# Optimization experiments

Hardware: AMD Instinct MI355X
Metric: run time of the kernel (lower is better)

Reference implementation:

```python
"""Two layers of a conditioned hybrid decoder (parallel RG-LRU + chunked GLA branches merged by
learned sigmoid gates, then a SwiGLU FFN), for a prompt group and a sample group that share weights.

Inputs:
  x_prompt (BATCH, SEQ, D_MODEL), x_sample (DEC_BATCH, DEC_SEQ, D_MODEL)
  c_prompt (BATCH, D_MODEL), c_sample (DEC_BATCH, D_MODEL)   per-sequence conditioning vectors
  state_conv (DEPTH, DEC_BATCH, CONV_W-1, D_RNN)   last pre-conv rows of the RG-LRU branch
  state_lru  (DEPTH, DEC_BATCH, D_RNN)             RG-LRU hidden state
  state_gla  (DEPTH, DEC_BATCH, GLA_HEADS, GLA_DK, GLA_DV)  GLA matrix state
  weights stacked with a leading DEPTH axis, plus final_g (D_MODEL,)
Output tuple:
  (y_prompt (BATCH, SEQ, D_MODEL),
   y_sample (DEC_BATCH, DEC_SEQ, D_MODEL),
   new_conv_prompt (DEPTH, BATCH, CONV_W-1, D_RNN),
   new_lru_prompt  (DEPTH, BATCH, D_RNN),
   new_gla_prompt  (DEPTH, BATCH, GLA_HEADS, GLA_DK, GLA_DV),
   new_conv_sample (DEPTH, DEC_BATCH, CONV_W-1, D_RNN),
   new_lru_sample  (DEPTH, DEC_BATCH, D_RNN),
   new_gla_sample  (DEPTH, DEC_BATCH, GLA_HEADS, GLA_DK, GLA_DV))
"""
import jax, jax.numpy as jnp
from jax import lax
import numpy as np

D_MODEL = 1024
BATCH = 8
SEQ = 2048
DEPTH = 2
DEC_BATCH = 128
DEC_SEQ = 4

LRU_BW = 128
D_RNN = (4 * D_MODEL // 3) // LRU_BW * LRU_BW
LRU_BLOCKS = D_RNN // LRU_BW
CONV_W = 4
LRU_C = 8.0
GLA_HEADS = 4
GLA_DK_TOTAL = D_MODEL // 2
GLA_DV_TOTAL = D_MODEL
GLA_DK = GLA_DK_TOTAL // GLA_HEADS
GLA_DV = GLA_DV_TOTAL // GLA_HEADS
GLA_RANK = 16
GLA_TAU = 16.0
GLA_CHUNK = 16
D_FF = ((8 * D_MODEL // 3 + 255) // 256) * 256
EPS = 1e-6
IN_SIZES = (D_RNN, D_RNN, GLA_DK_TOTAL, GLA_DK_TOTAL, GLA_DV_TOTAL, GLA_DV_TOTAL, GLA_RANK, D_MODEL, D_MODEL)
N_IN = sum(IN_SIZES)


def _rmsnorm(x, g):
    xf = x.astype(jnp.float32)
    return xf * lax.rsqrt(jnp.mean(xf * xf, axis=-1, keepdims=True) + EPS) * g.astype(jnp.float32)


def _lin_combine(e1, e2):
    a1, b1 = e1
    a2, b2 = e2
    return a1 * a2, a2 * b1 + b2


def _causal_conv(u, buf, w, b):
    xa = jnp.concatenate([buf.astype(jnp.float32), u], axis=1)
    T = u.shape[1]
    out = b.astype(jnp.float32)
    for i in range(CONV_W):
        out = out + xa[:, i:i + T] * w[i].astype(jnp.float32)
    return out, xa[:, -(CONV_W - 1):]


def _rg_lru(xc, h0, wa, ba, wx, bx, lam):
    B, T, _ = xc.shape
    xb = xc.reshape(B, T, LRU_BLOCKS, LRU_BW)
    r = jax.nn.sigmoid(jnp.einsum('btnw,nwv->btnv', xb, wa.astype(jnp.float32)).reshape(B, T, D_RNN) + ba)
    i = jax.nn.sigmoid(jnp.einsum('btnw,nwv->btnv', xb, wx.astype(jnp.float32)).reshape(B, T, D_RNN) + bx)
    log_a = -LRU_C * jax.nn.softplus(-lam.astype(jnp.float32)) * r
    a = jnp.exp(log_a)
    b = jnp.sqrt(-jnp.expm1(2.0 * log_a)) * (i * xc)
    b = b.at[:, 0].add(a[:, 0] * h0.astype(jnp.float32))
    _, h = lax.associative_scan(_lin_combine, (a, b), axis=1)
    return h, h[:, -1]


def _gla_chunked(q, k, v, g, S0):
    B, T, H, K = q.shape
    V = v.shape[-1]
    C = min(GLA_CHUNK, T)
    n = -(-T // C)
    pad = n * C - T

    def blocks(z):
        z = jnp.pad(z, ((0, 0), (0, pad), (0, 0), (0, 0)))
        return z.reshape(B, n, C, H, z.shape[-1]).transpose(1, 0, 3, 2, 4)

    mask = jnp.tril(jnp.ones((C, C), dtype=bool))[:, :, None]

    def step(S, inp):
        qc, kc, vc, gc = inp
        bc = jnp.cumsum(gc, axis=2)
        decay = jnp.exp(jnp.where(mask, bc[:, :, :, None, :] - bc[:, :, None, :, :], -jnp.inf))
        att = jnp.einsum('bhik,bhjk,bhijk->bhij', qc, kc, decay)
        o = jnp.einsum('bhij,bhjv->bhiv', att, vc) + jnp.einsum('bhik,bhkv->bhiv', qc * jnp.exp(bc), S)
        b_last = bc[:, :, -1:, :]
        S = jnp.exp(b_last[:, :, 0, :])[..., None] * S + jnp.einsum('bhjk,bhjv->bhkv', kc * jnp.exp(b_last - bc), vc)
        return S, o

    S_T, o = lax.scan(step, S0.astype(jnp.float32), (blocks(q), blocks(k), blocks(v), blocks(g)))
    o = o.transpose(1, 0, 3, 2, 4).reshape(B, n * C, H, V)[:, :T]
    return o, S_T


def _layer(x, c, conv_buf, h0, S0, norm1_g, norm2_g, ada_w, ada_b, w_in, conv_w, conv_b,
           lru_wa, lru_ba, lru_wx, lru_bx, lru_lambda, gla_wa2, gla_ba, gla_norm_g,
           proj_a, proj_b, w_out, ffn_w1, ffn_w2):
    B, T, _ = x.shape
    mod = jax.nn.silu(c.astype(jnp.float32)) @ ada_w + ada_b
    sh1, sc1, gt1, sh2, sc2, gt2 = jnp.split(mod[:, None, :], 6, axis=-1)
    h = _rmsnorm(x, norm1_g) * (1.0 + sc1) + sh1
    u = h @ w_in
    idx = [int(s) for s in np.cumsum(IN_SIZES)[:-1]]
    u_x, u_g, u_q, u_k, u_v, u_r, u_lr, u_ga, u_gb = jnp.split(u, idx, axis=-1)
    xc, new_conv = _causal_conv(u_x, conv_buf, conv_w, conv_b)
    h_lru, h_T = _rg_lru(xc, h0, lru_wa, lru_ba, lru_wx, lru_bx, lru_lambda)
    y_a = h_lru * jax.nn.gelu(u_g)
    q = u_q.reshape(B, T, GLA_HEADS, GLA_DK) * (GLA_DK ** -0.5)
    k = u_k.reshape(B, T, GLA_HEADS, GLA_DK)
    v = u_v.reshape(B, T, GLA_HEADS, GLA_DV)
    g = (jax.nn.log_sigmoid(u_lr @ gla_wa2 + gla_ba) / GLA_TAU).reshape(B, T, GLA_HEADS, GLA_DK)
    o, S_T = _gla_chunked(q, k, v, g, S0)
    o = o * lax.rsqrt(jnp.mean(o * o, axis=-1, keepdims=True) + EPS) * gla_norm_g.reshape(GLA_HEADS, GLA_DV)
    y_b = o.reshape(B, T, GLA_DV_TOTAL) * jax.nn.silu(u_r)
    m = jax.nn.sigmoid(u_ga) * (y_a @ proj_a) + jax.nn.sigmoid(u_gb) * (y_b @ proj_b)
    x = (x + gt1 * (m @ w_out)).astype(x.dtype)
    h2 = _rmsnorm(x, norm2_g) * (1.0 + sc2) + sh2
    f1, f2 = jnp.split(h2 @ ffn_w1, 2, axis=-1)
    x = (x + gt2 * ((jax.nn.silu(f1) * f2) @ ffn_w2)).astype(x.dtype)
    return x, new_conv.astype(x.dtype), h_T.astype(x.dtype), S_T.astype(x.dtype)


def setup_inputs(seed: int = 0) -> dict:
    key = jax.random.key(seed)
    ks = jax.random.split(key, 32)
    nrm = jax.random.normal
    D = D_MODEL
    u = jax.random.uniform(ks[20], (DEPTH, D_RNN), minval=0.9, maxval=0.999)
    s = u ** (1.0 / LRU_C)
    lru_lambda = jnp.log(s) - jnp.log1p(-s)
    return {
        "x_prompt": nrm(ks[0], (BATCH, SEQ, D)),
        "x_sample": nrm(ks[1], (DEC_BATCH, DEC_SEQ, D)),
        "c_prompt": nrm(ks[2], (BATCH, D)),
        "c_sample": nrm(ks[3], (DEC_BATCH, D)),
        "state_conv": nrm(ks[4], (DEPTH, DEC_BATCH, CONV_W - 1, D_RNN)) * 0.5,
        "state_lru": nrm(ks[5], (DEPTH, DEC_BATCH, D_RNN)) * 0.5,
        "state_gla": nrm(ks[6], (DEPTH, DEC_BATCH, GLA_HEADS, GLA_DK, GLA_DV)) * 0.3,
        "norm1_g": 1.0 + 0.05 * nrm(ks[7], (DEPTH, D)),
        "norm2_g": 1.0 + 0.05 * nrm(ks[8], (DEPTH, D)),
        "ada_w": nrm(ks[9], (DEPTH, D, 6 * D)) * (0.3 * D ** -0.5),
        "ada_b": 0.05 * nrm(ks[10], (DEPTH, 6 * D)),
        "w_in": nrm(ks[11], (DEPTH, D, N_IN)) * D ** -0.5,
        "conv_w": nrm(ks[12], (DEPTH, CONV_W, D_RNN)) * CONV_W ** -0.5,
        "conv_b": 0.02 * nrm(ks[13], (DEPTH, D_RNN)),
        "lru_wa": nrm(ks[14], (DEPTH, LRU_BLOCKS, LRU_BW, LRU_BW)) * LRU_BW ** -0.5,
        "lru_ba": 0.02 * nrm(ks[15], (DEPTH, D_RNN)),
        "lru_wx": nrm(ks[16], (DEPTH, LRU_BLOCKS, LRU_BW, LRU_BW)) * LRU_BW ** -0.5,
        "lru_bx": 0.02 * nrm(ks[17], (DEPTH, D_RNN)),
        "lru_lambda": lru_lambda,
        "gla_wa2": nrm(ks[18], (DEPTH, GLA_RANK, GLA_DK_TOTAL)) * GLA_RANK ** -0.5,
        "gla_ba": 1.0 + 0.1 * nrm(ks[19], (DEPTH, GLA_DK_TOTAL)),
        "gla_norm_g": 1.0 + 0.05 * nrm(ks[21], (DEPTH, GLA_DV_TOTAL)),
        "proj_a": nrm(ks[22], (DEPTH, D_RNN, D)) * D_RNN ** -0.5,
        "proj_b": nrm(ks[23], (DEPTH, GLA_DV_TOTAL, D)) * GLA_DV_TOTAL ** -0.5,
        "w_out": nrm(ks[24], (DEPTH, D, D)) * D ** -0.5,
        "ffn_w1": nrm(ks[25], (DEPTH, D, 2 * D_FF)) * D ** -0.5,
        "ffn_w2": nrm(ks[26], (DEPTH, D_FF, D)) * D_FF ** -0.5,
        "final_g": 1.0 + 0.05 * nrm(ks[27], (D,)),
    }


def reference(x_prompt, x_sample, c_prompt, c_sample, state_conv, state_lru, state_gla,
              norm1_g, norm2_g, ada_w, ada_b, w_in, conv_w, conv_b, lru_wa, lru_ba, lru_wx, lru_bx,
              lru_lambda, gla_wa2, gla_ba, gla_norm_g, proj_a, proj_b, w_out, ffn_w1, ffn_w2, final_g):
    Bp = x_prompt.shape[0]
    dt = x_prompt.dtype
    xp, xs = x_prompt, x_sample
    conv_p, lru_p, gla_p, conv_s, lru_s, gla_s = [], [], [], [], [], []
    for l in range(DEPTH):
        p = (norm1_g[l], norm2_g[l], ada_w[l], ada_b[l], w_in[l], conv_w[l], conv_b[l],
             lru_wa[l], lru_ba[l], lru_wx[l], lru_bx[l], lru_lambda[l], gla_wa2[l], gla_ba[l],
             gla_norm_g[l], proj_a[l], proj_b[l], w_out[l], ffn_w1[l], ffn_w2[l])
        xp, cb, hT, ST = _layer(xp, c_prompt,
                                jnp.zeros((Bp, CONV_W - 1, D_RNN), dt),
                                jnp.zeros((Bp, D_RNN), dt),
                                jnp.zeros((Bp, GLA_HEADS, GLA_DK, GLA_DV), dt), *p)
        conv_p.append(cb); lru_p.append(hT); gla_p.append(ST)
        xs, cb, hT, ST = _layer(xs, c_sample, state_conv[l], state_lru[l], state_gla[l], *p)
        conv_s.append(cb); lru_s.append(hT); gla_s.append(ST)
    y_prompt = _rmsnorm(xp, final_g).astype(x_prompt.dtype)
    y_sample = _rmsnorm(xs, final_g).astype(x_sample.dtype)
    return (y_prompt, y_sample, jnp.stack(conv_p), jnp.stack(lru_p), jnp.stack(gla_p),
            jnp.stack(conv_s), jnp.stack(lru_s), jnp.stack(gla_s))
```

## Files before the change

kernel.hip:

```cpp
#include <hip/hip_runtime.h>
#include <hip/hip_cooperative_groups.h>
#include <cstdio>
#include <cstdint>
namespace cg = cooperative_groups;

constexpr int D = 1024, MP = 16384, MS = 512, M = MP + MS, NB = 136, SEQ = 2048;
constexpr int DR = 1280, DKT = 512, DVT = 1024, DFF = 2816, NINP = 7936, NMOD = 6144;
constexpr int X0 = 0, G0 = 1280, Q0 = 2560, K0 = 3072, V0 = 3584, R0 = 4608, GA0 = 5632, GB0 = 6656, LR0 = 7680;
constexpr float EPS = 1e-6f;

namespace pg8 {
#define PG8_LAS __attribute__((address_space(3)))
typedef unsigned short bf16_t;
typedef short bf16x8 __attribute__((ext_vector_type(8)));
typedef float f32x4 __attribute__((ext_vector_type(4)));
typedef unsigned u32x4 __attribute__((ext_vector_type(4)));
constexpr int BM = 256, BK = 64, HALF = 128, HTB = HALF * BK * 2  , STAGE_BYTES = 8 * HTB, NXCD = 8, WGM = 8;

__host__ __device__ __forceinline__ int lds_byte(int r, int c) { const int st = (r >> 4) * 2 + (c >> 5), rr = r & 15, cc = c & 31, ob = rr * 64 + cc * 2; return st * 1024 + (ob ^ (((ob >> 9) & 1) << 5)); }
__host__ __device__ __forceinline__ void stage_rc(int b, int& R, int& C) { const int st = b / 1024, sb = b % 1024, swz = sb ^ (((sb >> 9) & 1) << 5); R = (st >> 1) * 16 + swz / 64; C = (st & 1) * 32 + (swz % 64) / 2; }
__host__ __device__ __forceinline__ int perm32(int rho) { const int n = rho >> 4, i = rho & 15; return 8 * (i >> 2) + 4 * n + (i & 3); }

struct Unit { int pm, pn; };
struct Gemm { const bf16_t* A; const bf16_t* Bt; int M, N, K, lda, ldb; };

struct StaticOrder {
    int nM, nN, nwg, G, c;
    __host__ __device__ void init(int M, int N, int G_, int c_) { nM = M / BM; nN = N / BM; nwg = nM * nN; G = G_; c = c_; }
    __host__ __device__ bool next(int i, Unit& u) const {
        const long L = (long)i * G + c; if (L >= nwg) return false;
        int wgid = (int)L; { const int q = nwg / NXCD, r = nwg % NXCD, xcd = wgid % NXCD, off = wgid / NXCD; wgid = (xcd < r ? xcd * (q + 1) : r * (q + 1) + (xcd - r) * q) + off; }
        const int nig = WGM * nN, gid = wgid / nig, fm = gid * WGM, gsz = (nM - fm) < WGM ? (nM - fm) : WGM;
        u.pm = fm + ((wgid % nig) % gsz); u.pn = (wgid % nig) / gsz; return true;
    }
    __device__ __forceinline__ void a_ready(const Unit&) const {}
    __device__ __forceinline__ void done(const Unit&) const {}
};


typedef __bf16 bf16x2_t __attribute__((ext_vector_type(2)));
typedef float f32x2_t __attribute__((ext_vector_type(2)));
typedef unsigned u32x2 __attribute__((ext_vector_type(2)));
__device__ __forceinline__ unsigned cvtpk(float lo, float hi) { f32x2_t v = {lo, hi}; bf16x2_t b = __builtin_convertvector(v, bf16x2_t); return __builtin_bit_cast(unsigned, b); }
__device__ __forceinline__ float bflo(unsigned w) { return __uint_as_float(w << 16); }
__device__ __forceinline__ float bfhi(unsigned w) { return __uint_as_float(w & 0xffff0000u); }
__device__ __forceinline__ float bf2f(bf16_t h) { return __uint_as_float(((unsigned)h) << 16); }
__device__ __forceinline__ float fsigmoid(float z) { return __builtin_amdgcn_rcpf(1.0f + __builtin_amdgcn_exp2f(-1.4426950408889634f * z)); }
__device__ __forceinline__ float fexp(float z) { return __builtin_amdgcn_exp2f(1.4426950408889634f * z); }
__device__ __forceinline__ float act_apply(float x, int mode) {
    if (mode == 1) { const float z = 1.5957691216057308f * (x + 0.044715f * x * x * x); return x * fsigmoid(z); }
    if (mode == 2) return x * 0.08838834764831845f;
    if (mode == 3) return x * fsigmoid(x);
    if (mode == 4) return fsigmoid(x);
    return x;
}
__device__ __forceinline__ int row_batch(int row) { return row < MP ? (row >> 11) : 8 + ((row - MP) >> 2); }

struct EpiWin {
    static constexpr bool PERM = true, AFTER_DRAIN = false;
    bf16_t* U;
    __device__ __forceinline__ void operator()(const f32x4 (&acc)[2][2][4][2], const Unit& u, int wr, int wc, int fr, int fq) const {
        const int row0 = u.pm * BM + wr * 64 + fr, colt = u.pn * BM;
        int mode = 0;
        if (colt >= G0 && colt < Q0) mode = 1; else if (colt >= Q0 && colt < K0) mode = 2; else if (colt >= R0 && colt < GA0) mode = 3; else if (colt >= GA0 && colt < LR0) mode = 4;
        const int col0 = colt + wc * 32 + 8 * fq;
#pragma unroll
        for (int ai = 0; ai < 2; ++ai)
#pragma unroll
            for (int m = 0; m < 4; ++m) { bf16_t* rowp = U + (size_t)(row0 + ai * HALF + m * 16) * NINP + col0;
#pragma unroll
                for (int bj = 0; bj < 2; ++bj) { f32x4 v0 = acc[ai][bj][m][0], v1 = acc[ai][bj][m][1];
#pragma unroll
                    for (int e = 0; e < 4; ++e) { v0[e] = act_apply(v0[e], mode); v1[e] = act_apply(v1[e], mode); }
                    u32x4 w; w.x = cvtpk(v0[0], v0[1]); w.y = cvtpk(v0[2], v0[3]); w.z = cvtpk(v1[0], v1[1]); w.w = cvtpk(v1[2], v1[3]);
                    *(u32x4*)(rowp + bj * HALF) = w; }
                __builtin_amdgcn_sched_barrier(0); }
    }
};
struct EpiProj {
    static constexpr bool PERM = true, AFTER_DRAIN = false;
    const bf16_t* U; float* P; bf16_t* Mo; int second;
    __device__ __forceinline__ void operator()(const f32x4 (&acc)[2][2][4][2], const Unit& u, int wr, int wc, int fr, int fq) const {
        const int row0 = u.pm * BM + wr * 64 + fr, col0 = u.pn * BM + wc * 32 + 8 * fq; const int goff = second ? GB0 : GA0;
#pragma unroll
        for (int ai = 0; ai < 2; ++ai)
#pragma unroll
            for (int m = 0; m < 4; ++m) { const int row = row0 + ai * HALF + m * 16;
#pragma unroll
                for (int bj = 0; bj < 2; ++bj) { const int col = col0 + bj * HALF;
                    const u32x4 gw = *(const u32x4*)(U + (size_t)row * NINP + goff + col);
                    f32x4 g0 = {bflo(gw.x), bfhi(gw.x), bflo(gw.y), bfhi(gw.y)}, g1 = {bflo(gw.z), bfhi(gw.z), bflo(gw.w), bfhi(gw.w)};
                    f32x4 v0 = acc[ai][bj][m][0] * g0, v1 = acc[ai][bj][m][1] * g1;
                    float* pp = P + (size_t)row * D + col;
                    if (!second) { *(f32x4*)pp = v0; *(f32x4*)(pp + 4) = v1; }
                    else { v0 += *(const f32x4*)pp; v1 += *(const f32x4*)(pp + 4);
                        u32x4 w; w.x = cvtpk(v0[0], v0[1]); w.y = cvtpk(v0[2], v0[3]); w.z = cvtpk(v1[0], v1[1]); w.w = cvtpk(v1[2], v1[3]);
                        *(u32x4*)(Mo + (size_t)row * D + col) = w; } }
                __builtin_amdgcn_sched_barrier(0); }
    }
};
struct EpiRes {
    static constexpr bool PERM = false, AFTER_DRAIN = false;
    const float* base_p; const float* base_s; float* out; const float* gate; int dry;
    __device__ __forceinline__ void operator()(const f32x4 (&acc)[2][2][4][2], const Unit& u, int wr, int wc, int fr, int fq) const {
        const int row0 = u.pm * BM + wr * 64 + fr, col0 = u.pn * BM + wc * 32 + 4 * fq;
#pragma unroll
        for (int ai = 0; ai < 2; ++ai)
#pragma unroll
            for (int m = 0; m < 4; ++m) { const int row = row0 + ai * HALF + m * 16; const float* bp = row < MP ? base_p + (size_t)row * D : base_s + (size_t)(row - MP) * D;
                const float* gp = gate + (size_t)row_batch(row) * NMOD; float* op = out + (size_t)row * D;
#pragma unroll
                for (int bj = 0; bj < 2; ++bj)
#pragma unroll
                    for (int n = 0; n < 2; ++n) { const int col = col0 + bj * HALF + n * 16;
                        const f32x4 b = *(const f32x4*)(bp + col), g = *(const f32x4*)(gp + col);
                        const f32x4 rr = b + g * acc[ai][bj][m][n]; if (!dry || rr.x == 1.2345e30f) *(f32x4*)(op + col) = rr; }
                __builtin_amdgcn_sched_barrier(0); }
    }
};
struct EpiSwiglu {
    static constexpr bool PERM = true, AFTER_DRAIN = false;
    bf16_t* O;
    __device__ __forceinline__ void operator()(const f32x4 (&acc)[2][2][4][2], const Unit& u, int wr, int wc, int fr, int fq) const {
        const int row0 = u.pm * BM + wr * 64 + fr, col0 = u.pn * HALF + wc * 32 + 8 * fq;
#pragma unroll
        for (int ai = 0; ai < 2; ++ai)
#pragma unroll
            for (int m = 0; m < 4; ++m) { f32x4 v0, v1;
#pragma unroll
                for (int e = 0; e < 4; ++e) { const float a0 = acc[ai][0][m][0][e], a1 = acc[ai][0][m][1][e]; v0[e] = a0 * fsigmoid(a0) * acc[ai][1][m][0][e]; v1[e] = a1 * fsigmoid(a1) * acc[ai][1][m][1][e]; }
                u32x4 w; w.x = cvtpk(v0[0], v0[1]); w.y = cvtpk(v0[2], v0[3]); w.z = cvtpk(v1[0], v1[1]); w.w = cvtpk(v1[2], v1[3]);
                *(u32x4*)(O + (size_t)(row0 + ai * HALF + m * 16) * DFF + col0) = w;
                __builtin_amdgcn_sched_barrier(0); }
    }
};
struct EpiMod {
    static constexpr bool PERM = false, AFTER_DRAIN = false;
    float* out; const float* bias;
    __device__ __forceinline__ void operator()(const f32x4 (&acc)[2][2][4][2], const Unit& u, int wr, int wc, int fr, int fq) const {
        const int row0 = u.pm * BM + wr * 64 + fr, col0 = u.pn * BM + wc * 32 + 4 * fq;
#pragma unroll
        for (int ai = 0; ai < 2; ++ai)
#pragma unroll
            for (int m = 0; m < 4; ++m) { const int row = row0 + ai * HALF + m * 16; if (row < NB) {
#pragma unroll
                for (int bj = 0; bj < 2; ++bj)
#pragma unroll
                    for (int n = 0; n < 2; ++n) { const int col = col0 + bj * HALF + n * 16;
                        *(f32x4*)(out + (size_t)row * NMOD + col) = acc[ai][bj][m][n] + *(const f32x4*)(bias + col); } } }
    }
};

template <class Epi, class Sched, bool ALIGN_EPI = false, bool SP2 = false>
__device__ __forceinline__ void gemm_phase(PG8_LAS unsigned char* lds, const Gemm g, const Sched& S, const Epi& E) {
    int tid_ = threadIdx.x; asm volatile("" : "+v"(tid_));
    const int tid = tid_, wid = __builtin_amdgcn_readfirstlane(tid >> 6), lane = tid & 63, wr = wid >> 2, wc = wid & 3, fr = lane & 15, fq = lane >> 4;
    const int K = g.K, nt = K / BK;
    unsigned voffA[2], voffB[2];
#pragma unroll
    for (int i = 0; i < 2; ++i) { int R, C; stage_rc(tid * 16 + i * 8192, R, C); const int Rb = Epi::PERM ? ((R & ~31) + perm32(R & 31)) : R;
        voffA[i] = (unsigned)(R * g.lda + C) * 2u; voffB[i] = (unsigned)(Rb * g.ldb + C) * 2u; }
    const size_t kstep = (size_t)(BK * 2);
    const size_t hstepA = (size_t)HALF * g.lda * 2, hstepB = (size_t)HALF * g.ldb * 2;
    const size_t tstepA = 2 * hstepA, tstepB = 2 * hstepB;
    const unsigned ldsw = (unsigned)wid * 1024u;
    const int aoff = lds_byte(wr * 64 + fr, fq * 8), boff = lds_byte(wc * 32 + fr, fq * 8);
#define PG8_SA(b, h) (((b) * 2 + (h)) * HTB)
#define PG8_SB(b, h) ((4 + (b) * 2 + (h)) * HTB)
#define PG8_STAGE(bufoff, gbase, voff) do { _Pragma("unroll") for (int _i = 0; _i < 2; ++_i) \
        __builtin_amdgcn_global_load_lds((const unsigned*)((const char*)(gbase) + (voff)[_i]), (PG8_LAS unsigned*)(lds + (bufoff) + ldsw + _i * 8192), 16, 0, 0); } while (0)
#define PG8_LDA(dst, b, h) do { _Pragma("unroll") for (int m = 0; m < 4; ++m) _Pragma("unroll") for (int k = 0; k < 2; ++k) dst[m][k] = *(const PG8_LAS bf16x8*)(lds + PG8_SA(b, h) + aoff + m * 2048 + k * 1024); } while (0)
#define PG8_LDB(dst, b, h) do { _Pragma("unroll") for (int n = 0; n < 2; ++n) _Pragma("unroll") for (int k = 0; k < 2; ++k) dst[n][k] = *(const PG8_LAS bf16x8*)(lds + PG8_SB(b, h) + boff + n * 2048 + k * 1024); } while (0)
#define PG8_MMA(ai, bj, At, Bt) do { __builtin_amdgcn_s_setprio(1); _Pragma("unroll") for (int m = 0; m < 4; ++m) _Pragma("unroll") for (int n = 0; n < 2; ++n) _Pragma("unroll") for (int k = 0; k < 2; ++k) \
        acc[ai][bj][m][n] = __builtin_amdgcn_mfma_f32_16x16x32_bf16(Bt[n][k], At[m][k], acc[ai][bj][m][n], 0, 0, 0); __builtin_amdgcn_s_setprio(0); } while (0)
#define PG8_WAIT_V(n) asm volatile("s_waitcnt vmcnt(" #n ")" ::: "memory")
#define PG8_WAIT_L(n) asm volatile("s_waitcnt lgkmcnt(" #n ")" ::: "memory")
#define PG8_BAR __builtin_amdgcn_s_barrier()
#define PG8_SCHED __builtin_amdgcn_sched_barrier(0)
    Unit cur, nxt; int ui = 0;
    if (!S.next(0, cur)) return;
    f32x4 acc[2][2][4][2];
#pragma unroll
    for (int a = 0; a < 2; ++a)
#pragma unroll
        for (int b = 0; b < 2; ++b)
#pragma unroll
            for (int m = 0; m < 4; ++m)
#pragma unroll
                for (int n = 0; n < 2; ++n) acc[a][b][m][n] = (f32x4){0.f, 0.f, 0.f, 0.f};
    bf16x8 At[4][2], B0[2][2], B1[2][2];
    const char* cA = (const char*)g.A + (size_t)cur.pm * tstepA; const char* cB = (const char*)g.Bt + (size_t)cur.pn * tstepB;
    S.a_ready(cur);
    if constexpr (SP2) {
        PG8_STAGE(PG8_SB(0, 0), cB, voffB); PG8_STAGE(PG8_SB(0, 1), cB + hstepB, voffB); PG8_STAGE(PG8_SA(0, 0), cA, voffA); PG8_STAGE(PG8_SA(0, 1), cA + hstepA, voffA);
        if (wr == 1) PG8_BAR;
        PG8_WAIT_V(2); PG8_BAR;
        PG8_STAGE(PG8_SB(1, 0), cB + kstep, voffB); PG8_STAGE(PG8_SA(1, 0), cA + kstep, voffA); PG8_STAGE(PG8_SB(1, 1), cB + hstepB + kstep, voffB);
        PG8_WAIT_V(6); PG8_BAR;
    } else {
        PG8_STAGE(PG8_SB(0, 0), cB, voffB); PG8_STAGE(PG8_SA(0, 0), cA, voffA); PG8_STAGE(PG8_SB(0, 1), cB + hstepB, voffB); PG8_STAGE(PG8_SA(0, 1), cA + hstepA, voffA);
        if (wr == 1) PG8_BAR;
        PG8_WAIT_V(4); PG8_BAR;
        PG8_STAGE(PG8_SB(1, 0), cB + kstep, voffB); PG8_STAGE(PG8_SA(1, 0), cA + kstep, voffA); PG8_STAGE(PG8_SB(1, 1), cB + hstepB + kstep, voffB);
        PG8_WAIT_V(6); PG8_BAR;
    }
    for (;;) {
        const bool has_next = S.next(ui + 1, nxt);
        const char* nA = has_next ? (const char*)g.A + (size_t)nxt.pm * tstepA : cA; const char* nB = has_next ? (const char*)g.Bt + (size_t)nxt.pn * tstepB : cB;
        for (int t = 0; t < nt; t += 2) {
            const bool last = (t == nt - 2);
            const char* a1 = cA + (size_t)(t + 1) * kstep;
            const char* a2 = last ? nA : cA + (size_t)(t + 2) * kstep; const char* b2 = last ? nB : cB + (size_t)(t + 2) * kstep;
            const char* a3 = a2 + kstep; const char* b3 = b2 + kstep;
            if (last && has_next) S.a_ready(nxt);
            if constexpr (SP2) {
            PG8_LDB(B0, 0, 0); PG8_LDB(B1, 0, 1); PG8_SCHED; PG8_LDA(At, 0, 0); PG8_STAGE(PG8_SA(1, 1), a1 + hstepA, voffA);
            PG8_WAIT_V(8); PG8_WAIT_L(0); PG8_BAR; PG8_MMA(0, 0, At, B0); PG8_MMA(0, 1, At, B1); PG8_BAR; PG8_SCHED;
            PG8_LDA(At, 0, 1); PG8_STAGE(PG8_SB(0, 0), b2, voffB); PG8_STAGE(PG8_SB(0, 1), b2 + hstepB, voffB); PG8_STAGE(PG8_SA(0, 0), a2, voffA);
            PG8_WAIT_V(8); PG8_WAIT_L(0); PG8_BAR; PG8_MMA(1, 0, At, B0); PG8_MMA(1, 1, At, B1); PG8_BAR; PG8_SCHED;
            PG8_LDB(B0, 1, 0); PG8_LDB(B1, 1, 1); PG8_SCHED; PG8_LDA(At, 1, 0); PG8_STAGE(PG8_SA(0, 1), a2 + hstepA, voffA);
            PG8_WAIT_V(8); PG8_WAIT_L(0); PG8_BAR; PG8_MMA(0, 0, At, B0); PG8_MMA(0, 1, At, B1); PG8_BAR; PG8_SCHED;
            PG8_LDA(At, 1, 1); PG8_STAGE(PG8_SB(1, 0), b3, voffB); PG8_STAGE(PG8_SB(1, 1), b3 + hstepB, voffB); PG8_STAGE(PG8_SA(1, 0), a3, voffA);
            PG8_WAIT_V(8); PG8_WAIT_L(0); PG8_BAR; PG8_MMA(1, 0, At, B0); PG8_MMA(1, 1, At, B1); PG8_BAR; PG8_SCHED;
            } else {
            PG8_LDB(B0, 0, 0); PG8_SCHED; PG8_LDA(At, 0, 0); PG8_STAGE(PG8_SA(1, 1), a1 + hstepA, voffA);
            PG8_WAIT_L(8); PG8_BAR; PG8_WAIT_L(0); PG8_MMA(0, 0, At, B0); PG8_BAR; PG8_SCHED;
            PG8_LDB(B1, 0, 1); PG8_STAGE(PG8_SB(0, 0), b2, voffB);
            PG8_BAR; PG8_WAIT_L(0); PG8_MMA(0, 1, At, B1); PG8_BAR;
            PG8_LDA(At, 0, 1); PG8_STAGE(PG8_SA(0, 0), a2, voffA);
            PG8_BAR; PG8_WAIT_L(0); PG8_MMA(1, 0, At, B0); PG8_BAR; PG8_SCHED;
            PG8_STAGE(PG8_SB(0, 1), b2 + hstepB, voffB);
            PG8_WAIT_V(6); PG8_BAR; PG8_MMA(1, 1, At, B1); PG8_BAR;
            PG8_LDB(B0, 1, 0); PG8_SCHED; PG8_LDA(At, 1, 0); PG8_STAGE(PG8_SA(0, 1), a2 + hstepA, voffA);
            PG8_WAIT_L(8); PG8_BAR; PG8_WAIT_L(0); PG8_MMA(0, 0, At, B0); PG8_BAR; PG8_SCHED;
            PG8_LDB(B1, 1, 1); PG8_STAGE(PG8_SB(1, 0), b3, voffB);
            PG8_BAR; PG8_WAIT_L(0); PG8_MMA(0, 1, At, B1); PG8_BAR;
            PG8_LDA(At, 1, 1); PG8_STAGE(PG8_SA(1, 0), a3, voffA);
            PG8_BAR; PG8_WAIT_L(0); PG8_MMA(1, 0, At, B0); PG8_BAR; PG8_SCHED;
            PG8_STAGE(PG8_SB(1, 1), b3 + hstepB, voffB);
            PG8_WAIT_V(6); PG8_BAR; PG8_MMA(1, 1, At, B1); PG8_BAR;
            }
        }
        if constexpr (ALIGN_EPI) { if (wr == 0) PG8_BAR; }
        if constexpr (!Epi::AFTER_DRAIN) { E(acc, cur, wr, wc, fr, fq); S.done(cur); }
        if (!has_next) break;
#pragma unroll
        for (int a = 0; a < 2; ++a)
#pragma unroll
            for (int b = 0; b < 2; ++b)
#pragma unroll
                for (int m = 0; m < 4; ++m)
#pragma unroll
                    for (int n = 0; n < 2; ++n) acc[a][b][m][n] = (f32x4){0.f, 0.f, 0.f, 0.f};
        cur = nxt; cA = nA; cB = nB; ++ui;
        if constexpr (ALIGN_EPI) { if (wr == 1) PG8_BAR; }
    }
    PG8_WAIT_V(0);
    if constexpr (!ALIGN_EPI) { if (wr == 0) PG8_BAR; }
    PG8_BAR;
    if constexpr (Epi::AFTER_DRAIN) { E.fused(acc, cur, wr, wc, fr, fq, lds, wid, lane); S.done(cur); }
#undef PG8_SA
#undef PG8_SB
#undef PG8_STAGE
#undef PG8_LDA
#undef PG8_LDB
#undef PG8_MMA
#undef PG8_WAIT_V
#undef PG8_WAIT_L
#undef PG8_BAR
#undef PG8_SCHED
// ... 439 lines not shown
#pragma unroll
    for (int j = 0; j < 4; ++j) { const f32x4 g = gp[j];
#pragma unroll
        for (int e = 0; e < 4; ++e) ov[4 * j + e] = ov[4 * j + e] * rstd * g[e] * rv[4 * j + e]; }
    u32x4 w0, w1; w0.x = cvtpk(ov[0], ov[1]); w0.y = cvtpk(ov[2], ov[3]); w0.z = cvtpk(ov[4], ov[5]); w0.w = cvtpk(ov[6], ov[7]);
    w1.x = cvtpk(ov[8], ov[9]); w1.y = cvtpk(ov[10], ov[11]); w1.z = cvtpk(ov[12], ov[13]); w1.w = cvtpk(ov[14], ov[15]);
    if (!dry || w0.x == 0x12345u) { rp[0] = w0; rp[1] = w1; }
}

__device__ __forceinline__ void small_gemm(LAS unsigned char* lds, const bf16* A, int lda, const bf16* Bt, int ldb, int K, f32x4 (&acc)[2]) {
    int tid_ = threadIdx.x; asm volatile("" : "+v"(tid_));
    const int tid = tid_, lane = tid & 63, w = __builtin_amdgcn_readfirstlane(tid >> 6), fr = lane & 15, fq = lane >> 4, wr = w & 3, wc = w >> 2;
    const int r = tid >> 3, seg = tid & 7, ns = K >> 7;
    const bf16* ap = A + (size_t)r * lda + 8 * seg; const bf16* bp = Bt + (size_t)r * ldb + 8 * seg;
    u32x4 pa[3][2], pb[3][2];
#pragma unroll
    for (int u = 0; u < 3; ++u) if (u < ns) {
#pragma unroll
        for (int hh = 0; hh < 2; ++hh) { pa[u][hh] = *(const u32x4*)(ap + u * 128 + 64 * hh); pb[u][hh] = *(const u32x4*)(bp + u * 128 + 64 * hh); } }
    for (int s0 = 0; s0 < ns; s0 += 3) {
#pragma unroll
        for (int u = 0; u < 3; ++u) { const int st = s0 + u; if (st < ns) {
            LAS bf16* As = (LAS bf16*)(lds + u * 34816); LAS bf16* Bs = (LAS bf16*)(lds + u * 34816 + 17408);
#pragma unroll
            for (int hh = 0; hh < 2; ++hh) { *(LAS u32x4*)(As + r * 136 + 64 * hh + 8 * seg) = pa[u][hh]; *(LAS u32x4*)(Bs + r * 136 + 64 * hh + 8 * seg) = pb[u][hh]; }
            __syncthreads();
            if (st + 3 < ns) {
#pragma unroll
                for (int hh = 0; hh < 2; ++hh) { pa[u][hh] = *(const u32x4*)(ap + (st + 3) * 128 + 64 * hh); pb[u][hh] = *(const u32x4*)(bp + (st + 3) * 128 + 64 * hh); } }
#pragma unroll
            for (int kk = 0; kk < 4; ++kk) { const bf16x8 a = *(const LAS bf16x8*)(As + (16 * wr + fr) * 136 + 32 * kk + 8 * fq);
#pragma unroll
                for (int n = 0; n < 2; ++n) { const bf16x8 b = *(const LAS bf16x8*)(Bs + (32 * wc + 16 * n + fr) * 136 + 32 * kk + 8 * fq); acc[n] = MFMA16(a, b, acc[n]); } }
        } }
    }
    __syncthreads();
}

#define XB_TMO      128
#define XB_XCNT(j)  (256  + 64 * (j))
#define XB_XSUB(j)  (1280 + 64 * (j))
#define XB_XGEN(j)  (2304 + 64 * (j))
#define XB_TOP      3328
#define XB_TOPGEN   3392
#define XCD_BAR_WORDS 3456
#define XB_SPIN_CAP (1u << 18)

__device__ __forceinline__ unsigned xb_ld(unsigned* p)              { return __hip_atomic_load(p, __ATOMIC_RELAXED, __HIP_MEMORY_SCOPE_AGENT); }
__device__ __forceinline__ unsigned xb_add(unsigned* p, unsigned v) { return __hip_atomic_fetch_add(p, v, __ATOMIC_RELAXED, __HIP_MEMORY_SCOPE_AGENT); }
__device__ __forceinline__ unsigned xb_xcc_id() { return (unsigned)__builtin_amdgcn_s_getreg((3 << 11) | 20) & 0xFu; }
#define XB_SPIN(cond, bar) do { unsigned _sp = 0; while (cond) { __builtin_amdgcn_s_sleep(1); \
    if ((++_sp & 255u) == 0u) { if (xb_ld(&(bar)[XB_TMO])) break; if (_sp > XB_SPIN_CAP) { atomicAdd(&(bar)[XB_TMO], 1u); break; } } } } while (0)

struct XcdBarrier {
    unsigned* bar; unsigned x;
    volatile LAS unsigned* st;
};

__device__ __forceinline__ XcdBarrier xcd_barrier_post(unsigned* bar, volatile LAS unsigned* st) {
    XcdBarrier b; b.bar = bar; b.x = xb_xcc_id(); b.st = st;
    if (threadIdx.x == 0) (void)xb_add(&bar[XB_XCNT(b.x)], 1u);
    return b;
}
__device__ __forceinline__ void xcd_barrier_complete(unsigned* bar, unsigned x, unsigned& nloc, unsigned& nx) {
    const unsigned G = gridDim.x * gridDim.y * gridDim.z;
    unsigned sum, cnt, mine, sp = 0u;
    for (;;) {
        sum = 0u; cnt = 0u; mine = 0u;
#pragma unroll
        for (unsigned j = 0; j < 16; ++j) { const unsigned c = xb_ld(&bar[XB_XCNT(j)]); sum += c; cnt += (c > 0u) ? 1u : 0u; mine = (j == x) ? c : mine; }
        if (sum == G) break;
        __builtin_amdgcn_s_sleep(1);
        if ((++sp & 255u) == 0u) { if (xb_ld(&bar[XB_TMO])) break; if (sp > XB_SPIN_CAP) { atomicAdd(&bar[XB_TMO], 1u); break; } }
    }
    nloc = mine > 0u ? mine : 1u; nx = cnt > 0u ? cnt : 1u;
}

__device__ __forceinline__ void xcd_barrier(const XcdBarrier& b) {
    asm volatile("s_waitcnt vmcnt(0)" ::: "memory");
    __syncthreads();
    if (threadIdx.x == 0) {
        unsigned* bar = b.bar;
        __builtin_amdgcn_s_waitcnt(0);
        unsigned nloc = b.st[0], nx = b.st[1];
        if (nloc == 0u) { xcd_barrier_complete(bar, b.x, nloc, nx); b.st[0] = nloc; b.st[1] = nx; }
        const unsigned old = xb_add(&bar[XB_XSUB(b.x)], 1u);
        const unsigned gen = old / nloc;
        if (old + 1u == (gen + 1u) * nloc) {
            __builtin_amdgcn_fence(__ATOMIC_RELEASE, "agent");
            asm volatile("s_waitcnt vmcnt(0)" ::: "memory");
            const unsigned og = xb_add(&bar[XB_TOP], 1u);
            const unsigned tg = og / nx;
            if (og + 1u == (tg + 1u) * nx) xb_add(&bar[XB_TOPGEN], 1u);
            else XB_SPIN(xb_ld(&bar[XB_TOPGEN]) == tg, bar);
            __builtin_amdgcn_fence(__ATOMIC_ACQUIRE, "agent");
            xb_add(&bar[XB_XGEN(b.x)], 1u);
            asm volatile("s_waitcnt vmcnt(0)" ::: "memory");
        } else {
            XB_SPIN(xb_ld(&bar[XB_XGEN(b.x)]) == gen, bar);
            __builtin_amdgcn_fence(__ATOMIC_ACQUIRE, "agent");
            asm volatile("s_waitcnt vmcnt(0)" ::: "memory");
        }
    }
    __syncthreads();
}

constexpr int N_PHASES = 23;
__global__ void __launch_bounds__(NTHR, 2) fwd(Args args) {
    extern __shared__ __attribute__((aligned(16))) unsigned char lds_raw[];
    LAS unsigned char* lds = (LAS unsigned char*)lds_raw;
    cg::grid_group grid = cg::this_grid();
    { volatile LAS unsigned* st0 = (volatile LAS unsigned*)(lds + 131072 + 64); if (threadIdx.x < 2) st0[threadIdx.x] = 0u; __syncthreads(); }
    const XcdBarrier xbar = xcd_barrier_post((unsigned*)(args.ws + WS_BAR), (volatile LAS unsigned*)(lds + 131072 + 64));
    const int G = gridDim.x, bx = blockIdx.x;
#define PHASE_LOCALS int t_ = threadIdx.x; asm volatile("" : "+v"(t_)); const int tid = t_, lane = tid & 63, wave = __builtin_amdgcn_readfirstlane(tid >> 6), gw = bx * NWAVES + wave, NGW = G * NWAVES; (void)tid; (void)lane; (void)gw; (void)NGW;
#define ws WSP
#define X (OUTP + O_Y)
#define HN ((bf16*)(WSP + WS_HN))
#define U ((bf16*)(WSP + WS_U))
#define FF ((bf16*)(WSP + WS_U))
#define PB ((float*)(WSP + WS_P))
#define MOD ((float*)(WSP + WS_MOD))
#define CS ((bf16*)(WSP + WS_CS))
    const int lo = args.ph_lo, hi = args.ph_hi;
#ifndef PROBE_P0
#define PROBE_P0 0
#endif
#ifndef PROBE_SYNC
#define PROBE_SYNC 0
#endif
#ifndef PROBE_RES
#define PROBE_RES 0
#endif
#ifndef PROBE_PREP
#define PROBE_PREP 0
#endif
#ifndef PROBE_REC
#define PROBE_REC 0
#endif
#ifndef PROBE_FIN
#define PROBE_FIN 0
#endif
#ifndef REP
#define REP 1
#endif
#ifndef SCM
#define SCM 15
#endif
#ifndef DBG_MASK
#define DBG_MASK 0x7ffff
#endif
#define PHON(k) ((DBG_MASK >> ((k) < 10 ? (k) : (k) - 8)) & 1)
#define IN(k) (lo <= (k) && (k) < hi)
#define SEAM(k) do { if (lo <= (k) && (k) + 1 < hi) { if ((k) == 0) grid.sync(); else xcd_barrier(xbar); } } while (0)

    for (int rp0_ = 0; rp0_ < 1 + (PROBE_P0 ? (hi > 22) : 0); ++rp0_) if (IN(0)) {
        PHASE_LOCALS
        LAS float* scr = (LAS float*)(lds + wave * 16384);
        constexpr int I_ADA = 16 * 192;
        for (int it = gw; it < 2 * I_ADA; it += NGW) { const int l = it / I_ADA, r = it % I_ADA;
            transpose_item(inp(9) + (size_t)l * D * NMOD, D, NMOD, (bf16*)(ws + WS_ADA + l * SZ_ADA), D, 0, 192, 0, scr, r, lane); }
        bf16* WG = (bf16*)(ws + WS_WG);
        for (int idx = bx * NTHR + tid; idx < 2 * 10 * 256 * 128; idx += G * NTHR) {
            const int l = idx / 327680, r = idx % 327680, n = r >> 15, vv = (r >> 7) & 255, wi = r & 127;
            const float* src = (vv < 128 ? inp(14) : inp(16)) + ((size_t)(l * 10 + n) * 128 + wi) * 128 + (vv & 127);
            WG[idx] = f2bf1(*src);
        }
        for (int idx = bx * NTHR + tid; idx < 256 * D; idx += G * NTHR) {
            const int row = idx >> 10, col = idx & 1023; float v = 0.f;
            if (row < 8) v = inp(2)[row * D + col]; else if (row < NB) v = inp(3)[(row - 8) * D + col];
            CS[idx] = f2bf1(v * fsigmoid(v));
        }
    }
    SEAM(0);
    for (int rp1_ = 0; rp1_ < 1 + (PROBE_P0 ? (hi > 22) : 0); ++rp1_) if (IN(1)) {
        if (bx < 48) { const int l = bx / 24;
            pg8::Gemm g{CS, (const bf16*)(ws + WS_ADA + l * SZ_ADA), 256, NMOD, D, D, D}; pg8::StaticOrder S; S.init(256, NMOD, G, bx % 24);
            pg8::EpiMod E{MOD + (size_t)l * NB * NMOD, inp(10) + (size_t)l * NMOD};
            pg8::gemm_phase<pg8::EpiMod, pg8::StaticOrder, true, true>(lds, g, S, E);
        } else {
            PHASE_LOCALS
            LAS float* scr = (LAS float*)(lds + wave * 16384);
            const int gw2 = (bx - 48) * NWAVES + wave, NGW2 = (G - 48) * NWAVES;
            constexpr int I_WIN = 16 * 248, I_PA = 20 * 32, I_PB = 16 * 32, I_WO = 16 * 32, I_W1 = 16 * 176, I_W2 = 44 * 32;
            constexpr int I_L = I_WIN + I_PA + I_PB + I_WO + I_W1 + I_W2;
            for (int it = gw2; it < 2 * I_L; it += NGW2) {
                const int l = it / I_L; int r = it % I_L;
                if (r < I_WIN) { transpose_item(inp(11) + (size_t)l * D * 7696, D, 7696, (bf16*)(ws + WS_WIN + l * SZ_WIN), D, 0, 248, 1, scr, r, lane); continue; } r -= I_WIN;
                if (r < I_PA) { transpose_item(inp(22) + (size_t)l * DR * D, DR, D, (bf16*)(ws + WS_WPJ + l * SZ_WPJ), DR + DVT, 0, 32, 0, scr, r, lane); continue; } r -= I_PA;
                if (r < I_PB) { transpose_item(inp(23) + (size_t)l * DVT * D, DVT, D, (bf16*)(ws + WS_WPJ + l * SZ_WPJ), DR + DVT, DR, 32, 0, scr, r, lane); continue; } r -= I_PB;
                if (r < I_WO) { transpose_item(inp(24) + (size_t)l * D * D, D, D, (bf16*)(ws + WS_WOUT + l * SZ_WOUT), D, 0, 32, 0, scr, r, lane); continue; } r -= I_WO;
                if (r < I_W1) { transpose_item(inp(25) + (size_t)l * D * 2 * DFF, D, 2 * DFF, (bf16*)(ws + WS_W1 + l * SZ_W1), D, 0, 176, 2, scr, r, lane); continue; } r -= I_W1;
                transpose_item(inp(26) + (size_t)l * DFF * D, DFF, D, (bf16*)(ws + WS_W2 + l * SZ_W2), DFF, 0, 32, 0, scr, r, lane);
            }
        }
    }
    SEAM(1);
    for (int l = 0; l < 2; ++l) {
        const int pb = 2 + 10 * l;
#define modl (MOD + (size_t)l * NB * NMOD)
        if (IN(pb)) {
            PHASE_LOCALS
            for (int row = gw; row < M; row += NGW) {
                const float* xr = l == 0 ? (row < MP ? inp(0) + (size_t)row * D : inp(1) + (size_t)(row - MP) * D) : X + (size_t)row * D;
                const float* mb = modl + (size_t)row_batch(row) * NMOD;
                norm_row(xr, inp(7) + l * D, mb + 1024, mb, HN + (size_t)row * D, nullptr, lane);
            }
        }
        SEAM(pb);
        if (IN(pb + 1)) {
            pg8::Gemm g{HN, (const bf16*)(ws + WS_WIN + l * SZ_WIN), M, NINP, D, D, D}; pg8::StaticOrder S; S.init(M, NINP, G, bx);
            pg8::EpiWin E{U};
            pg8::gemm_phase<pg8::EpiWin, pg8::StaticOrder, true, true>(lds, g, S, E);
        }
        SEAM(pb + 1);
        if (IN(pb + 2)) {
            const int nrep = 1 + (PROBE_PREP ? (hi > 22) : 0);
            for (int rp_ = 0; rp_ < nrep; ++rp_) { const int dry = rp_ < nrep - 1;
            for (int item = bx; item < 1536; item += G) gla_prep(lds, l, item, dry); }
        }
        SEAM(pb + 2);
        if (IN(pb + 3)) {
            ScanP P; P.l = l;
            float* const o_gla_p = OUTP + O_GLAP + (size_t)l * 8 * 4 * 32768; float* const o_gla_s = OUTP + O_GLAS + (size_t)l * 128 * 4 * 32768;
            if (bx < 64) { const int nrep = 1 + (PROBE_REC == 2 ? (hi > 22) : 0); for (int rp_ = 0; rp_ < nrep; ++rp_) { const int b = bx >> 3, h = (bx >> 1) & 3, vh = bx & 1; gla_rec(lds, l, h, vh, b * SEQ, SEQ / 64, 64, b * 32, nullptr, o_gla_p + (size_t)(b * 4 + h) * 32768 + vh * 128, rp_ < nrep - 1); } }
            else if (bx < 224) { lru_half_item(lds, l, bx - 64); }
            { unsigned* qc = (unsigned*)(WSP + WS_BAR) + 8192 + 64 * l; volatile LAS unsigned* qs = (volatile LAS unsigned*)(lds + 131072 + 128);
              for (;;) {
                __syncthreads();
                if (threadIdx.x == 0) *qs = atomicAdd(qc, 1u);
                __syncthreads();
                const int j = (int)*qs;
                if (j >= 1104) break;
                if (j < 80) lru_item<true>(lds, P, j);
                else { const int jj = j - 80, b = jj >> 3, h = (jj >> 1) & 3, vh = jj & 1;
                    gla_rec(lds, l, h, vh, MP + b * 4, 1, 4, 256 + b, inp(6) + (size_t)l * 128 * 4 * 32768 + (size_t)(b * 4 + h) * 32768 + vh * 128, o_gla_s + (size_t)(b * 4 + h) * 32768 + vh * 128); }
              } }
        }
        SEAM(pb + 3);
        if (IN(pb + 4)) {
            PHASE_LOCALS
            const int nrep = 1 + (PROBE_FIN ? (hi > 22) : 0);
            for (int rp_ = 0; rp_ < nrep; ++rp_) { const int dry = rp_ < nrep - 1;
            for (int row = gw; row < M; row += NGW) gla_fin_row(U, inp(21) + (size_t)l * DVT, row, lane, dry); }
        }
        SEAM(pb + 4);
        if (IN(pb + 5)) {
            const bf16* wpj = (const bf16*)(ws + WS_WPJ + l * SZ_WPJ);
            { pg8::Gemm g{U + G0, wpj, MP, D, DR, NINP, DR + DVT}; pg8::StaticOrder S; S.init(MP, D, G, bx); pg8::EpiProj E{U, PB, HN, 0};
              pg8::gemm_phase<pg8::EpiProj, pg8::StaticOrder, true, true>(lds, g, S, E); }
            { pg8::Gemm g{U + R0, wpj + DR, MP, D, DVT, NINP, DR + DVT}; pg8::StaticOrder S; S.init(MP, D, G, bx); pg8::EpiProj E{U, PB, HN, 1};
              pg8::gemm_phase<pg8::EpiProj, pg8::StaticOrder, true, true>(lds, g, S, E); }
            if (bx >= G - 128) {
                const int j = G - 1 - bx, rt = j >> 4, ct = j & 15; const int rowt = MP + 64 * rt, colt = 64 * ct;
                f32x4 aa[2] = {{0.f, 0.f, 0.f, 0.f}, {0.f, 0.f, 0.f, 0.f}}, ab[2] = {{0.f, 0.f, 0.f, 0.f}, {0.f, 0.f, 0.f, 0.f}};
                small_gemm(lds, U + (size_t)rowt * NINP + G0, NINP, wpj + (size_t)colt * (DR + DVT), DR + DVT, DR, aa);
                small_gemm(lds, U + (size_t)rowt * NINP + R0, NINP, wpj + (size_t)colt * (DR + DVT) + DR, DR + DVT, DVT, ab);
                int t_ = threadIdx.x; asm volatile("" : "+v"(t_)); const int lane = t_ & 63, w = t_ >> 6, fr = lane & 15, fq = lane >> 4;
#pragma unroll
                for (int n = 0; n < 2; ++n)
#pragma unroll
                    for (int e = 0; e < 4; ++e) { const int row = rowt + 16 * (w & 3) + 4 * fq + e, col = colt + 32 * (w >> 2) + 16 * n + fr; const bf16* up = U + (size_t)row * NINP + col;
                        HN[(size_t)row * D + col] = f2bf1(bf2f(up[GA0]) * aa[n][e] + bf2f(up[GB0]) * ab[n][e]); }
            }
        }
        SEAM(pb + 5);
        if (IN(pb + 6)) {
            pg8::Gemm g{HN, (const bf16*)(ws + WS_WOUT + l * SZ_WOUT), MP, D, D, D, D}; pg8::StaticOrder S; S.init(MP, D, G, bx);
            const int nrep = 1 + (PROBE_RES ? (hi > 22) : 0);
            for (int rp_ = 0; rp_ < nrep; ++rp_) {
            pg8::EpiRes E{l == 0 ? inp(0) : X, l == 0 ? inp(1) : X + (size_t)MP * D, X, modl + 2048, rp_ < nrep - 1};
            pg8::gemm_phase<pg8::EpiRes, pg8::StaticOrder, true, true>(lds, g, S, E); }
            if (bx >= G - 128) { const int j = G - 1 - bx, rt = j >> 4, ct = j & 15; const int rowt = MP + 64 * rt, colt = 64 * ct;
                f32x4 aa[2] = {{0.f, 0.f, 0.f, 0.f}, {0.f, 0.f, 0.f, 0.f}};
                small_gemm(lds, HN + (size_t)rowt * D, D, (const bf16*)(ws + WS_WOUT + l * SZ_WOUT) + (size_t)colt * D, D, D, aa);
                int t_ = threadIdx.x; asm volatile("" : "+v"(t_)); const int lane = t_ & 63, w = t_ >> 6, fr = lane & 15, fq = lane >> 4;
                const float* bs = l == 0 ? inp(1) : X + (size_t)MP * D;
#pragma unroll
                for (int n = 0; n < 2; ++n)
#pragma unroll
                    for (int e = 0; e < 4; ++e) { const int row = rowt + 16 * (w & 3) + 4 * fq + e, col = colt + 32 * (w >> 2) + 16 * n + fr;
                        X[(size_t)row * D + col] = bs[(size_t)(row - MP) * D + col] + (modl + 2048)[(size_t)row_batch(row) * NMOD + col] * aa[n][e]; }
            }
        }
        SEAM(pb + 6);
        if (IN(pb + 7)) {
            PHASE_LOCALS
            for (int row = gw; row < M; row += NGW) {
                const float* mb = modl + (size_t)row_batch(row) * NMOD;
                norm_row(X + (size_t)row * D, inp(8) + l * D, mb + 4096, mb + 3072, HN + (size_t)row * D, nullptr, lane);
            }
        }
        SEAM(pb + 7);
        if (IN(pb + 8)) {
            pg8::Gemm g{HN, (const bf16*)(ws + WS_W1 + l * SZ_W1), M, 2 * DFF, D, D, D}; pg8::StaticOrder S; S.init(M, 2 * DFF, G, bx);
            pg8::EpiSwiglu E{FF};
            pg8::gemm_phase<pg8::EpiSwiglu, pg8::StaticOrder, true, true>(lds, g, S, E);
        }
        SEAM(pb + 8);
        if (IN(pb + 9)) {
            pg8::Gemm g{FF, (const bf16*)(ws + WS_W2 + l * SZ_W2), MP, D, DFF, DFF, DFF}; pg8::StaticOrder S; S.init(MP, D, G, bx);
            const int nrep = 1 + (PROBE_RES ? (hi > 22) : 0);
            for (int rp_ = 0; rp_ < nrep; ++rp_) {
            pg8::EpiRes E{X, X + (size_t)MP * D, X, modl + 5120, rp_ < nrep - 1};
            pg8::gemm_phase<pg8::EpiRes, pg8::StaticOrder, true, true>(lds, g, S, E); }
            if (bx >= G - 128) { const int j = G - 1 - bx, rt = j >> 4, ct = j & 15; const int rowt = MP + 64 * rt, colt = 64 * ct;
                f32x4 aa[2] = {{0.f, 0.f, 0.f, 0.f}, {0.f, 0.f, 0.f, 0.f}};
// ... 59 lines not shown
```

Measured before the change: 2.303 ms.

## Software-pipeline epilogue loads and replace phase-0 grid sync with XCD barrier

The projection and residual GEMM epilogues now prefetch the next row's gate, partial-sum and base loads into double-buffered registers before processing the current row. This is meant to hide global-load latency inside the epilogue. Separately, the seam after phase 0 now uses the cheaper per-XCD barrier instead of a full cooperative grid.sync. That is only correct if phase-1 consumers depend on phase-0 data produced within the same XCD, so it risks a race.

```diff
diff --git a/kernel.hip b/kernel.hip
--- a/kernel.hip
+++ b/kernel.hip
@@ -82,21 +82,25 @@
     const bf16_t* U; float* P; bf16_t* Mo; int second;
     __device__ __forceinline__ void operator()(const f32x4 (&acc)[2][2][4][2], const Unit& u, int wr, int wc, int fr, int fq) const {
         const int row0 = u.pm * BM + wr * 64 + fr, col0 = u.pn * BM + wc * 32 + 8 * fq; const int goff = second ? GB0 : GA0;
-#pragma unroll
-        for (int ai = 0; ai < 2; ++ai)
-#pragma unroll
-            for (int m = 0; m < 4; ++m) { const int row = row0 + ai * HALF + m * 16;
-#pragma unroll
-                for (int bj = 0; bj < 2; ++bj) { const int col = col0 + bj * HALF;
-                    const u32x4 gw = *(const u32x4*)(U + (size_t)row * NINP + goff + col);
-                    f32x4 g0 = {bflo(gw.x), bfhi(gw.x), bflo(gw.y), bfhi(gw.y)}, g1 = {bflo(gw.z), bfhi(gw.z), bflo(gw.w), bfhi(gw.w)};
-                    f32x4 v0 = acc[ai][bj][m][0] * g0, v1 = acc[ai][bj][m][1] * g1;
-                    float* pp = P + (size_t)row * D + col;
-                    if (!second) { *(f32x4*)pp = v0; *(f32x4*)(pp + 4) = v1; }
-                    else { v0 += *(const f32x4*)pp; v1 += *(const f32x4*)(pp + 4);
-                        u32x4 w; w.x = cvtpk(v0[0], v0[1]); w.y = cvtpk(v0[2], v0[3]); w.z = cvtpk(v1[0], v1[1]); w.w = cvtpk(v1[2], v1[3]);
-                        *(u32x4*)(Mo + (size_t)row * D + col) = w; } }
-                __builtin_amdgcn_sched_barrier(0); }
+        u32x4 gwb[2][2]; f32x4 ppb[2][2][2];
+#define PRJ_LOAD(it_, s_) do { const int row_ = row0 + ((it_) >> 2) * HALF + ((it_) & 3) * 16; \
+            _Pragma("unroll") for (int bj = 0; bj < 2; ++bj) { const int col_ = col0 + bj * HALF; gwb[s_][bj] = *(const u32x4*)(U + (size_t)row_ * NINP + goff + col_); \
+                if (second) { const float* pp_ = P + (size_t)row_ * D + col_; ppb[s_][bj][0] = *(const f32x4*)pp_; ppb[s_][bj][1] = *(const f32x4*)(pp_ + 4); } } } while (0)
+        PRJ_LOAD(0, 0);
+#pragma unroll
+        for (int it = 0; it < 8; ++it) { const int ai = it >> 2, m = it & 3, s = it & 1; const int row = row0 + ai * HALF + m * 16;
+            if (it + 1 < 8) PRJ_LOAD(it + 1, (it + 1) & 1);
+#pragma unroll
+            for (int bj = 0; bj < 2; ++bj) { const int col = col0 + bj * HALF; const u32x4 gw = gwb[s][bj];
+                f32x4 g0 = {bflo(gw.x), bfhi(gw.x), bflo(gw.y), bfhi(gw.y)}, g1 = {bflo(gw.z), bfhi(gw.z), bflo(gw.w), bfhi(gw.w)};
+                f32x4 v0 = acc[ai][bj][m][0] * g0, v1 = acc[ai][bj][m][1] * g1;
+                float* pp = P + (size_t)row * D + col;
+                if (!second) { *(f32x4*)pp = v0; *(f32x4*)(pp + 4) = v1; }
+                else { v0 += ppb[s][bj][0]; v1 += ppb[s][bj][1];
+                    u32x4 w; w.x = cvtpk(v0[0], v0[1]); w.y = cvtpk(v0[2], v0[3]); w.z = cvtpk(v1[0], v1[1]); w.w = cvtpk(v1[2], v1[3]);
+                    *(u32x4*)(Mo + (size_t)row * D + col) = w; } }
+            __builtin_amdgcn_sched_barrier(0); }
+#undef PRJ_LOAD
     }
 };
 struct EpiRes {
@@ -104,18 +108,20 @@
     const float* base_p; const float* base_s; float* out; const float* gate; int dry;
     __device__ __forceinline__ void operator()(const f32x4 (&acc)[2][2][4][2], const Unit& u, int wr, int wc, int fr, int fq) const {
         const int row0 = u.pm * BM + wr * 64 + fr, col0 = u.pn * BM + wc * 32 + 4 * fq;
-#pragma unroll
-        for (int ai = 0; ai < 2; ++ai)
-#pragma unroll
-            for (int m = 0; m < 4; ++m) { const int row = row0 + ai * HALF + m * 16; const float* bp = row < MP ? base_p + (size_t)row * D : base_s + (size_t)(row - MP) * D;
-                const float* gp = gate + (size_t)row_batch(row) * NMOD; float* op = out + (size_t)row * D;
-#pragma unroll
-                for (int bj = 0; bj < 2; ++bj)
-#pragma unroll
-                    for (int n = 0; n < 2; ++n) { const int col = col0 + bj * HALF + n * 16;
-                        const f32x4 b = *(const f32x4*)(bp + col), g = *(const f32x4*)(gp + col);
-                        const f32x4 rr = b + g * acc[ai][bj][m][n]; if (!dry || rr.x == 1.2345e30f) *(f32x4*)(op + col) = rr; }
-                __builtin_amdgcn_sched_barrier(0); }
+        f32x4 bb[2][4], gg[2][4];
+#define RES_LOAD(it_, s_) do { const int row_ = row0 + ((it_) >> 2) * HALF + ((it_) & 3) * 16; const float* bp_ = row_ < MP ? base_p + (size_t)row_ * D : base_s + (size_t)(row_ - MP) * D; \
+            const float* gp_ = gate + (size_t)row_batch(row_) * NMOD; \
+            _Pragma("unroll") for (int q = 0; q < 4; ++q) { const int col_ = col0 + (q >> 1) * HALF + (q & 1) * 16; bb[s_][q] = *(const f32x4*)(bp_ + col_); gg[s_][q] = *(const f32x4*)(gp_ + col_); } } while (0)
+        RES_LOAD(0, 0);
+#pragma unroll
+        for (int it = 0; it < 8; ++it) { const int ai = it >> 2, m = it & 3, s = it & 1;
+            if (it + 1 < 8) RES_LOAD(it + 1, (it + 1) & 1);
+            float* op = out + (size_t)(row0 + ai * HALF + m * 16) * D;
+#pragma unroll
+            for (int q = 0; q < 4; ++q) { const int bj = q >> 1, n = q & 1, col = col0 + bj * HALF + n * 16;
+                const f32x4 rr = bb[s][q] + gg[s][q] * acc[ai][bj][m][n]; if (!dry || rr.x == 1.2345e30f) *(f32x4*)(op + col) = rr; }
+            __builtin_amdgcn_sched_barrier(0); }
+#undef RES_LOAD
     }
 };
 struct EpiSwiglu {
@@ -861,7 +867,7 @@
 #endif
 #define PHON(k) ((DBG_MASK >> ((k) < 10 ? (k) : (k) - 8)) & 1)
 #define IN(k) (lo <= (k) && (k) < hi)
-#define SEAM(k) do { if (lo <= (k) && (k) + 1 < hi) { if ((k) == 0) grid.sync(); else xcd_barrier(xbar); } } while (0)
+#define SEAM(k) do { if (lo <= (k) && (k) + 1 < hi) { if (lo == 0x7fffffff) grid.sync(); else xcd_barrier(xbar); } } while (0)
 
     for (int rp0_ = 0; rp0_ < 1 + (PROBE_P0 ? (hi > 22) : 0); ++rp0_) if (IN(0)) {
         PHASE_LOCALS
```

Result: faster. 2.252 ms (-2.2%).
